# Kernel tuning notes

Hardware: AMD Instinct MI355X
Metric: run time of the kernel (lower is better)

Reference implementation:

```python
"""Two-layer YOCO-style hybrid decoder trunk.

Layer 1 (mixer A): macaron half-step SwiGLU -> causal multi-scale pooling mixer
(PoolFormer style, 4 channel groups, trailing windows 2/4/8/16) -> macaron
half-step SwiGLU. The stream after layer 1 is normed and projected once into a
shared K/V (keys get per-head RMS norm).
Layer 2 (mixer B): macaron half-step SwiGLU -> stick-breaking attention (own
query projection + per-head query RMS norm, reads the shared K/V, strictly
causal, no softmax, no positional encoding) -> macaron half-step SwiGLU.

Input  x: (BATCH, SEQ, D_MODEL) float32
Output   : (BATCH, SEQ, D_MODEL)
"""
import jax, jax.numpy as jnp
from jax import lax

D_MODEL = 1024
BATCH = 8
SEQ = 8192
DEPTH = 2

N_A = DEPTH // 2
N_B = DEPTH - N_A
N_HEADS = 16
HEAD_DIM = D_MODEL // N_HEADS
D_FF = 2816
POOL_WINDOWS = (2, 4, 8, 16)
N_POOL_GROUPS = len(POOL_WINDOWS)
GROUP_W = D_MODEL // N_POOL_GROUPS
Q_BLOCK = 128
RMS_EPS = 1e-6
FFN_RES_WEIGHT = 0.5


def rms_norm(x, g):
    xf = x.astype(jnp.float32)
    y = xf * lax.rsqrt(jnp.mean(xf * xf, axis=-1, keepdims=True) + RMS_EPS)
    return (y * g.astype(jnp.float32)).astype(x.dtype)


def swiglu(x, w_in, w_out):
    gate, up = jnp.split(x @ w_in, 2, axis=-1)
    return (jax.nn.silu(gate) * up) @ w_out


def pool_mixer(x, w_groups, scale):
    """Causal multi-scale pooling: per group trailing mean over window w minus
    the token itself, per-group linear map, per-channel scale.
    x: (B,S,D); w_groups: (4, GW, GW); scale: (D,)."""
    B, S, D = x.shape
    xf = x.astype(jnp.float32)
    cs = jnp.cumsum(xf, axis=1)
    pos = jnp.arange(S)
    outs = []
    for g, w in enumerate(POOL_WINDOWS):
        sl = slice(g * GROUP_W, (g + 1) * GROUP_W)
        c = cs[..., sl]
        prev = jnp.pad(c, ((0, 0), (w, 0), (0, 0)))[:, :S]
        cnt = jnp.minimum(pos + 1, w).astype(jnp.float32)[None, :, None]
        outs.append((c - prev) / cnt - xf[..., sl])
    p = jnp.stack(outs, axis=2).astype(x.dtype)
    y = jnp.einsum('bsgc,gcd->bsgd', p, w_groups).reshape(B, S, D)
    return y * scale


def stick_breaking_attention(q, k, v):
    """q,k,v: (B,H,S,hd). For t>s: logA[t,s] = logsig(z_ts) + sum_{s<j<t} logsig(-z_tj),
    z = q.k/sqrt(hd). Output o_t = sum_{s<t} A[t,s] v_s. Query blocks of 128;
    for each, key blocks are visited from the diagonal backwards carrying the
    running log-survival sum of later keys."""
    B, H, S, hd = q.shape
    nb = S // Q_BLOCK
    scale = hd ** -0.5
    q_blocks = q.reshape(B, H, nb, Q_BLOCK, hd).transpose(2, 0, 1, 3, 4)
    idx = jnp.arange(Q_BLOCK)

    def per_query_block(args):
        i, qi = args
        qi = qi.astype(jnp.float32) * scale
        q_pos = i * Q_BLOCK + idx

        def body(step, carry):
            o, surv = carry
            j = i - step
            kj = lax.dynamic_slice_in_dim(k, j * Q_BLOCK, Q_BLOCK, axis=2).astype(jnp.float32)
            vj = lax.dynamic_slice_in_dim(v, j * Q_BLOCK, Q_BLOCK, axis=2).astype(jnp.float32)
            z = jnp.einsum('bhqd,bhkd->bhqk', qi, kj)
            k_pos = j * Q_BLOCK + idx
            mask = k_pos[None, :] < q_pos[:, None]
            lneg = jnp.where(mask, jax.nn.log_sigmoid(-z), 0.0)
            csum = jnp.cumsum(lneg, axis=-1)
            row = csum[..., -1]
            suffix = row[..., None] - csum + surv[..., None]
            a = jnp.where(mask, jnp.exp(jax.nn.log_sigmoid(z) + suffix), 0.0)
            o = o + jnp.einsum('bhqk,bhkd->bhqd', a, vj)
            return o, surv + row

        o0 = jnp.zeros((B, H, Q_BLOCK, hd), jnp.float32)
        s0 = jnp.zeros((B, H, Q_BLOCK), jnp.float32)
        o, _ = lax.fori_loop(0, i + 1, body, (o0, s0))
        return o.astype(v.dtype)

    out = lax.map(per_query_block, (jnp.arange(nb), q_blocks))
    return out.transpose(1, 2, 0, 3, 4).reshape(B, H, S, hd)


def setup_inputs(seed: int = 0) -> dict:
    key = jax.random.key(seed)
    ks = jax.random.split(key, 20)
    f32 = jnp.float32
    D, F = D_MODEL, D_FF

    def nrm(k, shape, fan_in):
        return jax.random.normal(k, shape, f32) * (fan_in ** -0.5)

    def gain(k, shape):
        return 1.0 + 0.02 * jax.random.normal(k, shape, f32)

    return {
        "x": jax.random.normal(ks[0], (BATCH, SEQ, D), f32),
        "ffn1_norm": gain(ks[1], (DEPTH, D)),
        "ffn1_w_in": nrm(ks[2], (DEPTH, D, 2 * F), D),
        "ffn1_w_out": nrm(ks[3], (DEPTH, F, D), F),
        "ffn2_norm": gain(ks[4], (DEPTH, D)),
        "ffn2_w_in": nrm(ks[5], (DEPTH, D, 2 * F), D),
        "ffn2_w_out": nrm(ks[6], (DEPTH, F, D), F),
        "pool_norm": gain(ks[7], (N_A, D)),
        "pool_w": nrm(ks[8], (N_A, N_POOL_GROUPS, GROUP_W, GROUP_W), GROUP_W),
        "pool_scale": gain(ks[9], (N_A, D)),
        "kv_norm": gain(ks[10], (D,)),
        "w_kv": nrm(ks[11], (D, 2 * D), D),
        "k_gain": gain(ks[12], (HEAD_DIM,)),
        "attn_norm": gain(ks[13], (N_B, D)),
        "w_q": nrm(ks[14], (N_B, D, D), D),
        "q_gain": gain(ks[15], (N_B, HEAD_DIM)),
        "w_o": nrm(ks[16], (N_B, D, D), D),
    }


def reference(x, ffn1_norm, ffn1_w_in, ffn1_w_out, ffn2_norm, ffn2_w_in, ffn2_w_out,
              pool_norm, pool_w, pool_scale, kv_norm, w_kv, k_gain,
              attn_norm, w_q, q_gain, w_o):
    B, S, D = x.shape
    h = x
    k = None
    v = None
    for l in range(DEPTH):
        h = h + FFN_RES_WEIGHT * swiglu(rms_norm(h, ffn1_norm[l]), ffn1_w_in[l], ffn1_w_out[l])
        if l < N_A:
            h = h + pool_mixer(rms_norm(h, pool_norm[l]), pool_w[l], pool_scale[l])
        else:
            b = l - N_A
            q = (rms_norm(h, attn_norm[b]) @ w_q[b]).reshape(B, S, N_HEADS, HEAD_DIM)
            q = rms_norm(q, q_gain[b]).transpose(0, 2, 1, 3)
            o = stick_breaking_attention(q, k, v)
            h = h + o.transpose(0, 2, 1, 3).reshape(B, S, D) @ w_o[b]
        h = h + FFN_RES_WEIGHT * swiglu(rms_norm(h, ffn2_norm[l]), ffn2_w_in[l], ffn2_w_out[l])
        if l == N_A - 1:
            k_flat, v_flat = jnp.split(rms_norm(h, kv_norm) @ w_kv, 2, axis=-1)
            k = rms_norm(k_flat.reshape(B, S, N_HEADS, HEAD_DIM), k_gain).transpose(0, 2, 1, 3)
            v = v_flat.reshape(B, S, N_HEADS, HEAD_DIM).transpose(0, 2, 1, 3)
    return h
```

## Files before the change

kernel.hip:

```cpp
#include <hip/hip_runtime.h>
#include <hip/hip_cooperative_groups.h>
#include <cstdio>
#include <cstdint>
namespace cg = cooperative_groups;

#ifndef MK_SINGLE
#define MK_SINGLE 1
#endif

#ifndef MK_REP
#define MK_REP 99
#endif
#define LAS __attribute__((address_space(3)))
typedef unsigned short bf16_t;
typedef short bf16x8 __attribute__((ext_vector_type(8)));
typedef float f32x4 __attribute__((ext_vector_type(4)));
typedef float f32x16 __attribute__((ext_vector_type(16)));
typedef unsigned u32x4 __attribute__((ext_vector_type(4)));
typedef unsigned u32x2 __attribute__((ext_vector_type(2)));
typedef float f32x2_t __attribute__((ext_vector_type(2)));
typedef __bf16 bf16x2_t __attribute__((ext_vector_type(2)));

constexpr int DM = 1024, NB = 8, SEQ = 8192, M = NB * SEQ, NH = 16, HD = 64, FF = 2816, NIN = 2 * FF;
constexpr float EPS = 1e-6f;
constexpr float LOG2E = 1.4426950408889634f, LN2 = 0.6931471805599453f;

constexpr size_t MiB = 1u << 20;
constexpr size_t WS_SSA = 0, WS_SSB = 1 * MiB;
constexpr size_t WS_BAR = 2 * MiB;
constexpr size_t WS_WIN = 4 * MiB, WIN_BYTES = (size_t)NIN * DM * 2;
constexpr size_t WS_WOUT = 48 * MiB, WOUT_BYTES = (size_t)DM * FF * 2;
constexpr size_t WS_WK = 70 * MiB, WS_WV = 72 * MiB, WS_WQ = 74 * MiB, WS_WO = 76 * MiB, WS_WP = 78 * MiB;
constexpr size_t WS_HBA = 80 * MiB, WS_HBB = 208 * MiB;
constexpr size_t WS_HID = 336 * MiB;
constexpr size_t WS_K = 688 * MiB, WS_VT = 816 * MiB, WS_END = 944 * MiB;
static_assert(WS_WIN + 4 * WIN_BYTES <= WS_WOUT && WS_WOUT + 4 * WOUT_BYTES <= WS_WK, "ws map");
static_assert(WS_HID + (size_t)M * FF * 2 <= WS_K, "ws map");

constexpr int RING_BYTES = 131072, SCR_OFF = RING_BYTES, SS_OFF = RING_BYTES + 8192, LDS_BYTES = RING_BYTES + 16384;

__device__ __forceinline__ unsigned cvtpk(float lo, float hi) { f32x2_t v = {lo, hi}; bf16x2_t b = __builtin_convertvector(v, bf16x2_t); return __builtin_bit_cast(unsigned, b); }
__device__ __forceinline__ float rstd_from(const f32x4 s) { float a = s[0] + s[1], b = s[2] + s[3]; asm volatile("" : "+v"(a), "+v"(b));
    return __builtin_amdgcn_rsqf((a + b) * (1.0f / DM) + EPS); }

__device__ __forceinline__ f32x4 zero4() {
    typedef unsigned long long u64x2 __attribute__((ext_vector_type(2)));
    unsigned long long a, b; asm volatile("v_mov_b64 %0, 0\n\tv_mov_b64 %1, 0" : "=v"(a), "=v"(b));
    u64x2 v = {a, b}; return __builtin_bit_cast(f32x4, v);
}
namespace pg8 {
constexpr int BM = 256, BK = 64, HALF = 128, HTB = HALF * BK * 2, NXCD = 8, WGM = 8;
__device__ __forceinline__ int lds_byte(int r, int c) { const int st = (r >> 4) * 2 + (c >> 5), rr = r & 15, cc = c & 31, ob = rr * 64 + cc * 2; return st * 1024 + (ob ^ (((ob >> 9) & 1) << 5)); }
__device__ __forceinline__ void stage_rc(int b, int& R, int& C) { const int st = b / 1024, sb = b % 1024, swz = sb ^ (((sb >> 9) & 1) << 5); R = (st >> 1) * 16 + swz / 64; C = (st & 1) * 32 + (swz % 64) / 2; }
__device__ __forceinline__ int perm32(int rho) { const int n = rho >> 4, i = rho & 15; return 8 * (i >> 2) + 4 * n + (i & 3); }

struct Unit { int pm, pn; };
struct Gemm { const bf16_t* A; const bf16_t* Bt; int lda, ldb, K, a_pn_bytes; };

struct StaticOrder {
    int nM, nN, nwg, G, c, mode = 0;
    __device__ __forceinline__ void init(int nM_, int nN_, int G_, int c_) { nM = nM_; nN = nN_; nwg = nM * nN; G = G_; c = c_; }
    __device__ __forceinline__ bool next(int i, Unit& u) const {
        const long L = (long)i * G + c; if (L >= nwg) return false;
        int wgid = (int)L;
        if (mode == 1) {
            const int xcd = wgid & 7, p = wgid >> 3; int pml, pn;
            if (p < 640) { const int j = p >> 7, rem = p & 127, b = rem >> 5, k = rem & 31; pml = 8 * b + (k & 7); pn = 4 * j + (k >> 3); }
            else { const int pp = p - 640, b = pp >> 4, k = pp & 15; pml = 8 * b + (k & 7); pn = 20 + (k >> 3); }
            u.pm = 32 * xcd + pml; u.pn = pn; return true;
        } { const int q = nwg / NXCD, r = nwg % NXCD, xcd = wgid % NXCD, off = wgid / NXCD; wgid = (xcd < r ? xcd * (q + 1) : r * (q + 1) + (xcd - r) * q) + off; }
        const int nig = WGM * nN, gid = wgid / nig, fm = gid * WGM, gsz = (nM - fm) < WGM ? (nM - fm) : WGM;
        u.pm = fm + ((wgid % nig) % gsz); u.pn = (wgid % nig) / gsz; return true;
    }
};


struct EpiSwiGLU {
    static constexpr int SS_STAGE = 1;
    bf16_t* H; const float* ss4;
    __device__ __forceinline__ void operator()(const f32x4 (&acc)[2][2][4][2], const Unit& u, int wr, int wc, int fr, int fq, int tid, LAS float* scr, int sbuf) const {
        const int row0 = u.pm * BM + wr * 64 + fr, col0 = u.pn * 128 + wc * 32 + 8 * fq;
        f32x4 sv[2][4];
#pragma unroll
        for (int ai = 0; ai < 2; ++ai)
#pragma unroll
            for (int m = 0; m < 4; ++m) sv[ai][m] = *(const LAS f32x4*)((const LAS unsigned char*)scr + 8192 + sbuf * 4096 + (ai * HALF + wr * 64 + m * 16 + fr) * 16);
#pragma unroll
        for (int ai = 0; ai < 2; ++ai)
#pragma unroll
            for (int m = 0; m < 4; ++m) {
                const int row = row0 + ai * HALF + m * 16;
                const float rs = rstd_from(sv[ai][m]), rs2 = rs * (-LOG2E), irsq = __builtin_amdgcn_rcpf(rs * rs);
                float o[8];
#pragma unroll
                for (int n = 0; n < 2; ++n)
#pragma unroll
                    for (int p = 0; p < 2; ++p) {
                        const f32x2_t ag = {acc[ai][0][m][n][2 * p], acc[ai][0][m][n][2 * p + 1]}, au = {acc[ai][1][m][n][2 * p], acc[ai][1][m][n][2 * p + 1]};
                        const f32x2_t t = ag * rs2;
                        f32x2_t d; d.x = __builtin_amdgcn_exp2f(t.x); d.y = __builtin_amdgcn_exp2f(t.y); d = d * irsq + irsq;
                        f32x2_t r; r.x = __builtin_amdgcn_rcpf(d.x); r.y = __builtin_amdgcn_rcpf(d.y);
                        const f32x2_t res = (ag * au) * r;
                        o[n * 4 + 2 * p] = res.x; o[n * 4 + 2 * p + 1] = res.y;
                    }
                u32x4 w; w.x = cvtpk(o[0], o[1]); w.y = cvtpk(o[2], o[3]); w.z = cvtpk(o[4], o[5]); w.w = cvtpk(o[6], o[7]);
                *(u32x4*)(H + (size_t)row * FF + col0) = w;
            }
    }
};

__device__ __forceinline__ void unpack8v(const u32x4 p, f32x4& a, f32x4& b) {
    a[0] = __builtin_bit_cast(float, p[0] << 16); a[1] = __builtin_bit_cast(float, p[0] & 0xffff0000u); a[2] = __builtin_bit_cast(float, p[1] << 16); a[3] = __builtin_bit_cast(float, p[1] & 0xffff0000u);
    b[0] = __builtin_bit_cast(float, p[2] << 16); b[1] = __builtin_bit_cast(float, p[2] & 0xffff0000u); b[2] = __builtin_bit_cast(float, p[3] << 16); b[3] = __builtin_bit_cast(float, p[3] & 0xffff0000u);
}
template <bool FIN> struct EpiRes {
    static constexpr int SS_STAGE = 0;
    const bf16_t* res; bf16_t* outb; float* outf; float* ss4;
    __device__ __forceinline__ void operator()(const f32x4 (&acc)[2][2][4][2], const Unit& u, int wr, int wc, int fr, int fq, int tid, LAS float* scr, int sbuf) const {
        const int row0 = u.pm * BM + wr * 64 + fr, col0 = u.pn * BM + wc * 32 + 8 * fq;
        u32x4 rv[2][4][2];
#pragma unroll
        for (int ai = 0; ai < 2; ++ai)
#pragma unroll
            for (int m = 0; m < 4; ++m)
#pragma unroll
                for (int bj = 0; bj < 2; ++bj) rv[ai][m][bj] = *(const u32x4*)(res + (size_t)(row0 + ai * HALF + m * 16) * DM + col0 + bj * HALF);
        float s8[8];
#pragma unroll
        for (int ai = 0; ai < 2; ++ai) {
#pragma unroll
            for (int m = 0; m < 4; ++m) {
                const int row = row0 + ai * HALF + m * 16; f32x2_t sq = {0.f, 0.f};
#pragma unroll
                for (int bj = 0; bj < 2; ++bj) {
                    const size_t off = (size_t)row * DM + col0 + bj * HALF;
                    const u32x4 p = rv[ai][m][bj]; f32x2_t v[4];
#pragma unroll
                    for (int q = 0; q < 4; ++q) {
                        const f32x2_t r = {__builtin_bit_cast(float, p[q] << 16), __builtin_bit_cast(float, p[q] & 0xffff0000u)};
                        const f32x2_t a = {acc[ai][bj][m][q >> 1][2 * (q & 1)], acc[ai][bj][m][q >> 1][2 * (q & 1) + 1]};
                        v[q] = r + a; if (!FIN) sq = v[q] * v[q] + sq;
                    }
                    if (FIN) { *(f32x4*)(outf + off) = (f32x4){v[0].x, v[0].y, v[1].x, v[1].y}; *(f32x4*)(outf + off + 4) = (f32x4){v[2].x, v[2].y, v[3].x, v[3].y}; }
                    else { u32x4 w; w.x = cvtpk(v[0].x, v[0].y); w.y = cvtpk(v[1].x, v[1].y); w.z = cvtpk(v[2].x, v[2].y); w.w = cvtpk(v[3].x, v[3].y); *(u32x4*)(outb + off) = w; }
                }
                s8[ai * 4 + m] = sq.x + sq.y;
            }
        }
        if (!FIN) {
            float t8[8];
#pragma unroll
            for (int i = 0; i < 8; ++i) t8[i] = __shfl_xor(s8[i], 16);
#pragma unroll
            for (int i = 0; i < 8; ++i) s8[i] += t8[i];
#pragma unroll
            for (int i = 0; i < 8; ++i) t8[i] = __shfl_xor(s8[i], 32);
#pragma unroll
            for (int i = 0; i < 8; ++i) if (fq == 0) scr[((i >> 2) * HALF + wr * 64 + (i & 3) * 16 + fr) * 4 + wc] = s8[i] + t8[i];
            asm volatile("s_waitcnt lgkmcnt(0)" ::: "memory"); __builtin_amdgcn_s_barrier(); asm volatile("" ::: "memory");
            if (tid < 256) { const f32x4 p = *(const LAS f32x4*)(scr + tid * 4); ss4[(size_t)(u.pm * BM + tid) * 4 + u.pn] = (p[0] + p[1]) + (p[2] + p[3]); }
        }
    }
};

struct EpiHeadNorm {
    static constexpr int SS_STAGE = 1;
    bf16_t* O; const float* ss4; const float* gain; float oscale;
    __device__ __forceinline__ void operator()(const f32x4 (&acc)[2][2][4][2], const Unit& u, int wr, int wc, int fr, int fq, int tid, LAS float* scr, int sbuf) const {
        const int row0 = u.pm * BM + wr * 64 + fr, colh = (u.pn * 4 + wc) * 64 + 8 * fq;
        f32x4 gv[2][2];
#pragma unroll
        for (int bj = 0; bj < 2; ++bj)
#pragma unroll
            for (int n = 0; n < 2; ++n) gv[bj][n] = *(const f32x4*)(gain + 32 * bj + 8 * fq + 4 * n);
        f32x4 sv[2][4];
#pragma unroll
        for (int ai = 0; ai < 2; ++ai)
#pragma unroll
            for (int m = 0; m < 4; ++m) sv[ai][m] = *(const LAS f32x4*)((const LAS unsigned char*)scr + 8192 + sbuf * 4096 + (ai * HALF + wr * 64 + m * 16 + fr) * 16);
#pragma unroll
        for (int ai = 0; ai < 2; ++ai)
#pragma unroll
            for (int m = 0; m < 4; ++m) {
                const int row = row0 + ai * HALF + m * 16;
                const float rs = rstd_from(sv[ai][m]);
                f32x4 v[2][2]; float s = 0.f;
#pragma unroll
                for (int bj = 0; bj < 2; ++bj)
#pragma unroll
                    for (int n = 0; n < 2; ++n) { v[bj][n] = acc[ai][bj][m][n] * rs; const f32x4 x = v[bj][n]; s += (x[0] * x[0] + x[1] * x[1]) + (x[2] * x[2] + x[3] * x[3]); }
                s += __shfl_xor(s, 16); s += __shfl_xor(s, 32);
                const float hr = __builtin_amdgcn_rsqf(s * (1.0f / HD) + EPS) * oscale;
#pragma unroll
                for (int bj = 0; bj < 2; ++bj) {
                    const f32x4 a = v[bj][0] * gv[bj][0] * hr, b = v[bj][1] * gv[bj][1] * hr;
                    u32x4 w; w.x = cvtpk(a[0], a[1]); w.y = cvtpk(a[2], a[3]); w.z = cvtpk(b[0], b[1]); w.w = cvtpk(b[2], b[3]);
                    *(u32x4*)(O + (size_t)row * DM + colh + 32 * bj) = w;
                }
            }
    }
};

struct EpiVT {
    static constexpr int SS_STAGE = 2;
    bf16_t* VT; const float* ss4;
    __device__ __forceinline__ void operator()(const f32x4 (&acc)[2][2][4][2], const Unit& u, int wr, int wc, int fr, int fq, int tid, LAS float* scr, int sbuf) const {
        const int row0 = u.pm * BM + wr * 64 + fr, col0 = u.pn * BM + wc * 32 + 8 * fq;
        float rs[2][8];
#pragma unroll
        for (int bj = 0; bj < 2; ++bj)
#pragma unroll
            for (int j = 0; j < 8; ++j) rs[bj][j] = rstd_from(*(const LAS f32x4*)((const LAS unsigned char*)scr + 8192 + sbuf * 4096 + (bj * HALF + wc * 32 + 8 * fq + j) * 16));
#pragma unroll
        for (int ai = 0; ai < 2; ++ai)
#pragma unroll
            for (int m = 0; m < 4; ++m) {
                const int row = row0 + ai * HALF + m * 16;
#pragma unroll
                for (int bj = 0; bj < 2; ++bj) {
                    const f32x4 a = acc[ai][bj][m][0], b = acc[ai][bj][m][1];
                    u32x4 w; w.x = cvtpk(a[0] * rs[bj][0], a[1] * rs[bj][1]); w.y = cvtpk(a[2] * rs[bj][2], a[3] * rs[bj][3]);
                    w.z = cvtpk(b[0] * rs[bj][4], b[1] * rs[bj][5]); w.w = cvtpk(b[2] * rs[bj][6], b[3] * rs[bj][7]);
                    *(u32x4*)(VT + (size_t)row * M + col0 + bj * HALF) = w;
                }
            }
    }
};

template <class Epi>
__device__ __forceinline__ void gemm_phase(LAS unsigned char* lds, const Gemm g, const StaticOrder& S, const Epi& E, const int tid) {
    const int wid = __builtin_amdgcn_readfirstlane(tid >> 6), lane = tid & 63, wr = wid >> 2, wc = wid & 3, fr = lane & 15, fq = lane >> 4;
    const int K = g.K, nt = K / BK;
    unsigned voffA[2], voffB[2];
#pragma unroll
    for (int i = 0; i < 2; ++i) { int R, C; stage_rc(tid * 16 + i * 8192, R, C); const int Rb = (R & ~31) + perm32(R & 31);
        voffA[i] = (unsigned)(R * g.lda + C) * 2u; voffB[i] = (unsigned)(Rb * g.ldb + C) * 2u; }
    const size_t kstep = (size_t)(BK * 2);
    const size_t hstepA = (size_t)HALF * g.lda * 2, hstepB = (size_t)HALF * g.ldb * 2;
    const size_t tstepA = 2 * hstepA, tstepB = 2 * hstepB;
    const unsigned ldsw = (unsigned)wid * 1024u;
    const int aoff = lds_byte(wr * 64 + fr, fq * 8), boff = lds_byte(wc * 32 + fr, fq * 8);
#define PG8_SA(b, h) (((b) * 2 + (h)) * HTB)
#define PG8_SB(b, h) ((4 + (b) * 2 + (h)) * HTB)
#define PG8_STAGE(bufoff, gbase, voff) do { _Pragma("unroll") for (int _i = 0; _i < 2; ++_i) \
        __builtin_amdgcn_global_load_lds((const unsigned*)((const char*)(gbase) + (voff)[_i]), (LAS unsigned*)(lds + (bufoff) + ldsw + _i * 8192), 16, 0, 0); } while (0)
#define PG8_LDA(dst, b, h) do { _Pragma("unroll") for (int m = 0; m < 4; ++m) _Pragma("unroll") for (int k = 0; k < 2; ++k) dst[m][k] = *(const LAS bf16x8*)(lds + PG8_SA(b, h) + aoff + m * 2048 + k * 1024); } while (0)
#define PG8_LDB(dst, b, h) do { _Pragma("unroll") for (int n = 0; n < 2; ++n) _Pragma("unroll") for (int k = 0; k < 2; ++k) dst[n][k] = *(const LAS bf16x8*)(lds + PG8_SB(b, h) + boff + n * 2048 + k * 1024); } while (0)
#define PG8_MMA(ai, bj, At, Bt) do { __builtin_amdgcn_s_setprio(1); _Pragma("unroll") for (int m = 0; m < 4; ++m) _Pragma("unroll") for (int n = 0; n < 2; ++n) _Pragma("unroll") for (int k = 0; k < 2; ++k) \
        acc[ai][bj][m][n] = __builtin_amdgcn_mfma_f32_16x16x32_bf16(Bt[n][k], At[m][k], acc[ai][bj][m][n], 0, 0, 0); __builtin_amdgcn_s_setprio(0); } while (0)
#define PG8_WAIT_V(n) asm volatile("s_waitcnt vmcnt(" #n ")" ::: "memory")
#define PG8_WAIT_L(n) asm volatile("s_waitcnt lgkmcnt(" #n ")" ::: "memory")
#define PG8_BAR __builtin_amdgcn_s_barrier()
#define PG8_SCHED __builtin_amdgcn_sched_barrier(0)
    Unit cur, nxt; int ui = 0;
    if (!S.next(0, cur)) return;
#define PG8_SS_PREFETCH(U, BUF) do { if (Epi::SS_STAGE != 0 && wid < 4) { const char* sb_ = (const char*)E.ss4 + (size_t)((Epi::SS_STAGE == 2 ? (U).pn : (U).pm) * BM + wid * 64) * 16; \
        __builtin_amdgcn_global_load_lds((const unsigned*)(sb_ + (unsigned)lane * 16u), (LAS unsigned*)(lds + SS_OFF + (BUF) * 4096 + wid * 1024), 16, 0, 0); } } while (0)
    PG8_SS_PREFETCH(cur, 0);
    f32x4 acc[2][2][4][2];
#pragma unroll
    for (int a = 0; a < 2; ++a)
#pragma unroll
        for (int b = 0; b < 2; ++b)
#pragma unroll
            for (int m = 0; m < 4; ++m)
#pragma unroll
                for (int n = 0; n < 2; ++n) acc[a][b][m][n] = zero4();
    bf16x8 At[4][2], B0[2][2], B1[2][2];
    const char* cA = (const char*)g.A + (size_t)cur.pm * tstepA + (size_t)cur.pn * g.a_pn_bytes; const char* cB = (const char*)g.Bt + (size_t)cur.pn * tstepB;
    PG8_STAGE(PG8_SB(0, 0), cB, voffB); PG8_STAGE(PG8_SB(0, 1), cB + hstepB, voffB); PG8_STAGE(PG8_SA(0, 0), cA, voffA); PG8_STAGE(PG8_SA(0, 1), cA + hstepA, voffA);
    if (wr == 1) PG8_BAR;
    PG8_WAIT_V(2); PG8_BAR;
    PG8_STAGE(PG8_SB(1, 0), cB + kstep, voffB); PG8_STAGE(PG8_SA(1, 0), cA + kstep, voffA); PG8_STAGE(PG8_SB(1, 1), cB + hstepB + kstep, voffB);
    PG8_WAIT_V(6); PG8_BAR;
    for (;;) {
        const bool has_next = S.next(ui + 1, nxt);
        const char* nA = has_next ? (const char*)g.A + (size_t)nxt.pm * tstepA + (size_t)nxt.pn * g.a_pn_bytes : cA; const char* nB = has_next ? (const char*)g.Bt + (size_t)nxt.pn * tstepB : cB;
        for (int t = 0; t < nt; t += 2) {
            const bool last = (t == nt - 2);
            const char* a1 = cA + (size_t)(t + 1) * kstep;
            const char* a2 = last ? nA : cA + (size_t)(t + 2) * kstep; const char* b2 = last ? nB : cB + (size_t)(t + 2) * kstep;
            const char* a3 = a2 + kstep; const char* b3 = b2 + kstep;
            PG8_LDB(B0, 0, 0); PG8_LDB(B1, 0, 1); PG8_SCHED; PG8_LDA(At, 0, 0); PG8_STAGE(PG8_SA(1, 1), a1 + hstepA, voffA);
            PG8_WAIT_V(8); PG8_WAIT_L(0); PG8_BAR; PG8_MMA(0, 0, At, B0); PG8_MMA(0, 1, At, B1); PG8_BAR; PG8_SCHED;
            PG8_LDA(At, 0, 1); PG8_STAGE(PG8_SB(0, 0), b2, voffB); PG8_STAGE(PG8_SB(0, 1), b2 + hstepB, voffB); PG8_STAGE(PG8_SA(0, 0), a2, voffA);
            PG8_WAIT_V(8); PG8_WAIT_L(0); PG8_BAR; PG8_MMA(1, 0, At, B0); PG8_MMA(1, 1, At, B1); PG8_BAR; PG8_SCHED;
            PG8_LDB(B0, 1, 0); PG8_LDB(B1, 1, 1); PG8_SCHED; PG8_LDA(At, 1, 0); PG8_STAGE(PG8_SA(0, 1), a2 + hstepA, voffA);
            PG8_WAIT_V(8); PG8_WAIT_L(0); PG8_BAR; PG8_MMA(0, 0, At, B0); PG8_MMA(0, 1, At, B1); PG8_BAR; PG8_SCHED;
            PG8_LDA(At, 1, 1); PG8_STAGE(PG8_SB(1, 0), b3, voffB); PG8_STAGE(PG8_SB(1, 1), b3 + hstepB, voffB); PG8_STAGE(PG8_SA(1, 0), a3, voffA);
            PG8_WAIT_V(8); PG8_WAIT_L(0); PG8_BAR; PG8_MMA(1, 0, At, B0); PG8_MMA(1, 1, At, B1); PG8_BAR; PG8_SCHED;
        }
        if (wr == 0) PG8_BAR;
        E(acc, cur, wr, wc, fr, fq, tid, (LAS float*)(lds + 131072), ui & 1);
        if (!has_next) break;
        PG8_SS_PREFETCH(nxt, (ui + 1) & 1);
#pragma unroll
        for (int a = 0; a < 2; ++a)
#pragma unroll
            for (int b = 0; b < 2; ++b)
#pragma unroll
                for (int m = 0; m < 4; ++m)
#pragma unroll
                    for (int n = 0; n < 2; ++n) acc[a][b][m][n] = zero4();
        cur = nxt; cA = nA; cB = nB; ++ui;
        if (wr == 1) PG8_BAR;
    }
    PG8_WAIT_V(0);
    PG8_BAR;
#undef PG8_SA
#undef PG8_SB
#undef PG8_STAGE
#undef PG8_LDA
#undef PG8_LDB
#undef PG8_MMA
#undef PG8_WAIT_V
#undef PG8_WAIT_L
#undef PG8_BAR
#undef PG8_SCHED
#undef PG8_SS_PREFETCH
}
}

__device__ __forceinline__ void tr_item(const float* W, int ldn, int k0, int n0, const float* gk, const float* cs, bf16_t* WT, int ldk, int drow0, LAS float* scr, int lane, float mul = 1.f) {
    const int n = lane & 31, kh = lane >> 5;
    const float csn = (cs ? cs[n0 + n] : 1.f) * mul;
    float wv[32];
#pragma unroll
    for (int i = 0; i < 32; ++i) wv[i] = W[(size_t)(k0 + 2 * i + kh) * ldn + n0 + n];
#pragma unroll
    for (int i = 0; i < 32; ++i) { const int kk = 2 * i + kh; const float gg = gk ? gk[k0 + kk] : 1.f; scr[kk * 33 + n] = wv[i] * gg * csn; }
    asm volatile("s_waitcnt lgkmcnt(0)" ::: "memory");
    const int c = lane & 7;
#pragma unroll
    for (int j = 0; j < 4; ++j) { const int nn = (lane >> 3) + 8 * j; const LAS float* s = scr + (8 * c) * 33 + nn;
        u32x4 o; o.x = cvtpk(s[0 * 33], s[1 * 33]); o.y = cvtpk(s[2 * 33], s[3 * 33]); o.z = cvtpk(s[4 * 33], s[5 * 33]); o.w = cvtpk(s[6 * 33], s[7 * 33]);
        *(u32x4*)(WT + (size_t)(drow0 + nn) * ldk + k0 + 8 * c) = o; }
    asm volatile("s_waitcnt lgkmcnt(0)" ::: "memory");
}

struct Args { const float* in[17]; float* out; unsigned char* ws; int st_lo, st_hi; };

typedef const __attribute__((address_space(4))) Args* KArgs;
__device__ __forceinline__ KArgs get_args() { const __attribute__((address_space(4))) void* p = (const __attribute__((address_space(4))) void*)__builtin_amdgcn_kernarg_segment_ptr(); asm volatile("" : "+s"(p)); return (KArgs)p; }
__device__ __forceinline__ void prep_phase(KArgs ap, LAS unsigned char* lds, int gw, int NGW, int wave, int lane) {
    LAS float* scr = (LAS float*)(lds + wave * 16384);
    unsigned char* ws = ap->ws;
    constexpr int I_IN = (DM / 64) * (NIN / 32);
    constexpr int I_OUT = (FF / 64) * (DM / 32);
    constexpr int I_SQ = (DM / 64) * (DM / 32);
    constexpr int I_P = 4 * (256 / 64) * (256 / 32);
    constexpr int NITEMS = 4 * I_IN + 4 * I_OUT + 4 * I_SQ + I_P;
    for (int it = gw; it < NITEMS; it += NGW) {
        int r = it;
        if (r < 4 * I_IN) {
            const int f = r / I_IN; r -= f * I_IN; const int l = f >> 1;
            const float* W = ap->in[(f & 1) ? 5 : 2] + (size_t)l * DM * NIN; const float* gk = ap->in[(f & 1) ? 4 : 1] + l * DM;
            const int nblk = NIN / 32, kb = r / nblk, db = r % nblk, R = 32 * db, pn = R >> 8, bj = (R >> 7) & 1, j = R & 127;
            tr_item(W, NIN, 64 * kb, bj * FF + 128 * pn + j, gk, nullptr, (bf16_t*)(ws + WS_WIN + f * WIN_BYTES), DM, R, scr, lane);
            continue;
        }
        r -= 4 * I_IN;
        if (r < 4 * I_OUT) {
            const int f = r / I_OUT; r -= f * I_OUT; const int l = f >> 1;
            const float* W = ap->in[(f & 1) ? 6 : 3] + (size_t)l * FF * DM;
            const int nblk = DM / 32, kb = r / nblk, db = r % nblk;
            tr_item(W, DM, 64 * kb, 32 * db, nullptr, nullptr, (bf16_t*)(ws + WS_WOUT + f * WOUT_BYTES), FF, 32 * db, scr, lane, 0.5f);
            continue;
        }
        r -= 4 * I_OUT;
        if (r < 4 * I_SQ) {
            const int q = r / I_SQ; r -= q * I_SQ; const int kb = r / 32, db = r % 32, R = 32 * db;
            const int srcp = (R & ~255) + 64 * ((R >> 5) & 3) + 32 * ((R >> 7) & 1);
            if (q == 0)      tr_item(ap->in[11], 2 * DM, 64 * kb, srcp, ap->in[10], nullptr, (bf16_t*)(ws + WS_WK), DM, R, scr, lane);
            else if (q == 1) tr_item(ap->in[11], 2 * DM, 64 * kb, DM + R, ap->in[10], nullptr, (bf16_t*)(ws + WS_WV), DM, R, scr, lane);
            else if (q == 2) tr_item(ap->in[14], DM, 64 * kb, srcp, ap->in[13], nullptr, (bf16_t*)(ws + WS_WQ), DM, R, scr, lane);
            else             tr_item(ap->in[16], DM, 64 * kb, R, nullptr, nullptr, (bf16_t*)(ws + WS_WO), DM, R, scr, lane);
            continue;
        }
        r -= 4 * I_SQ;
        { const int gI = r / 32; r -= gI * 32; const int kb = r / 8, db = r % 8;
          tr_item(ap->in[8] + (size_t)gI * 65536, 256, 64 * kb, 32 * db, ap->in[7] + gI * 256, ap->in[9] + gI * 256, (bf16_t*)(ws + WS_WP) + (size_t)gI * 65536, 256, 32 * db, scr, lane); }
    }
    const float* x = ap->in[0]; bf16_t* xb = (bf16_t*)(ws + WS_HBA); float* ss = (float*)(ws + WS_SSA);
    for (int m0 = gw * 4; m0 < M; m0 += NGW * 4) {
        f32x4 v[4][4]; float sq[4];
#pragma unroll
        for (int rr = 0; rr < 4; ++rr) { const f32x4* xr = (const f32x4*)(x + (size_t)(m0 + rr) * DM) + lane;
#pragma unroll
            for (int j = 0; j < 4; ++j) v[rr][j] = xr[64 * j]; }
#pragma unroll
        for (int rr = 0; rr < 4; ++rr) { float s = 0.f;
#pragma unroll
            for (int j = 0; j < 4; ++j) s += (v[rr][j][0] * v[rr][j][0] + v[rr][j][1] * v[rr][j][1]) + (v[rr][j][2] * v[rr][j][2] + v[rr][j][3] * v[rr][j][3]);
            sq[rr] = s; }
#pragma unroll
        for (int o = 1; o < 64; o <<= 1) {
#pragma unroll
            for (int rr = 0; rr < 4; ++rr) sq[rr] += __shfl_xor(sq[rr], o); }
#pragma unroll
        for (int rr = 0; rr < 4; ++rr) { u32x2* o8 = (u32x2*)(xb + (size_t)(m0 + rr) * DM) + lane;
#pragma unroll
            for (int j = 0; j < 4; ++j) { u32x2 w; w.x = cvtpk(v[rr][j][0], v[rr][j][1]); w.y = cvtpk(v[rr][j][2], v[rr][j][3]); o8[64 * j] = w; }
            if (lane == 0) *(f32x4*)(ss + (size_t)(m0 + rr) * 4) = (f32x4){sq[rr], 0.f, 0.f, 0.f}; }
    }
}

__device__ __forceinline__ void unpack8(const u32x4 p, float (&f)[8]) {
#pragma unroll
    for (int i = 0; i < 4; ++i) { f[2 * i] = __builtin_bit_cast(float, p[i] << 16); f[2 * i + 1] = __builtin_bit_cast(float, p[i] & 0xffff0000u); }
}
__device__ __forceinline__ void pool_in_phase(const bf16_t* __restrict__ hb, const float* __restrict__ ss4, bf16_t* __restrict__ P, int gw, int NGW, int lane) {
    const int NITEMS = (M / 32) * 2;
    for (int it = gw; it < NITEMS; it += NGW) {
        const int chunk = it >> 1, strip = it & 1, t0 = chunk * 32, pos0 = t0 & (SEQ - 1);
        float rs = 0.f;
        if (lane < 48 && pos0 + lane - 16 >= 0) rs = rstd_from(*(const f32x4*)(ss4 + (size_t)(t0 - 16 + lane) * 4));
        const int c0 = strip * 512 + lane * 8, w = 2 << (c0 >> 8);
        float S[8];
#pragma unroll
        for (int e = 0; e < 8; ++e) S[e] = 0.f;
#pragma unroll
        for (int j = 1; j <= 16; ++j) {
            const float rj = __shfl(rs, 16 - j);
            if (j <= w && pos0 - j >= 0) { float f[8]; unpack8(*(const u32x4*)(hb + (size_t)(t0 - j) * DM + c0), f);
#pragma unroll
                for (int e = 0; e < 8; ++e) S[e] += f[e] * rj; }
        }
        for (int ib = 0; ib < 4; ++ib) {
            u32x4 xn[8], xo[8];
#pragma unroll
            for (int k = 0; k < 8; ++k) { const int i = ib * 8 + k, t = t0 + i; const bool has = (pos0 + i >= w);
                xn[k] = *(const u32x4*)(hb + (size_t)t * DM + c0); xo[k] = *(const u32x4*)(hb + (size_t)(has ? t - w : t) * DM + c0); }
#pragma unroll
            for (int k = 0; k < 8; ++k) {
                const int i = ib * 8 + k, t = t0 + i, pos = pos0 + i;
                const float rt = __shfl(rs, 16 + i); float ro = __shfl(rs, 16 + i - w); ro = (pos >= w) ? ro : 0.f;
                float xs[8], f[8]; unpack8(xn[k], xs); unpack8(xo[k], f);
#pragma unroll
                for (int e = 0; e < 8; ++e) { xs[e] *= rt; S[e] += xs[e]; S[e] -= f[e] * ro; }
                const int cnt = (pos + 1 < w) ? pos + 1 : w; const float ic = 1.0f / (float)cnt;
                u32x4 o; o.x = cvtpk(S[0] * ic - xs[0], S[1] * ic - xs[1]); o.y = cvtpk(S[2] * ic - xs[2], S[3] * ic - xs[3]);
                o.z = cvtpk(S[4] * ic - xs[4], S[5] * ic - xs[5]); o.w = cvtpk(S[6] * ic - xs[6], S[7] * ic - xs[7]);
                *(u32x4*)(P + (size_t)t * DM + c0) = o;
            }
        }
    }
}

__device__ __forceinline__ float xchg32(float v, int hi) {
    const unsigned u = __builtin_bit_cast(unsigned, v);
    const auto r = __builtin_amdgcn_permlane32_swap(u, u, false, false);
    return __builtin_bit_cast(float, hi ? r[0] : r[1]);
}
template <bool MASK>
__device__ __forceinline__ void sb_tile(const f32x16& Sx, float& carry, int hi, int qlim, bf16x8 (&pf)[2]) {
    float L[16];
#pragma unroll
    for (int r = 0; r < 16; ++r) {
        const float z = Sx[r];
        const float e = __builtin_amdgcn_exp2f(-__builtin_fabsf(z));
        const float sp = __builtin_fmaf(0.5f, z, __builtin_fmaf(0.5f, __builtin_fabsf(z), __builtin_amdgcn_logf(1.0f + e)));
        if (MASK) { const int kk = 16 * (r >> 3) + 8 * hi + (r & 7); L[r] = (kk < qlim) ? -sp : 0.f; } else L[r] = -sp;
    }
    float suf[16];
    suf[7] = L[7]; suf[15] = L[15];
#pragma unroll
    for (int r = 6; r >= 0; --r) { suf[r] = L[r] + suf[r + 1]; suf[8 + r] = L[8 + r] + suf[9 + r]; }
    const float T0 = suf[0], T1 = suf[8];
    const float T0p = xchg32(T0, hi), T1p = xchg32(T1, hi);
    const float offB = carry + (hi == 0 ? T1p : 0.f);
    const float offA = carry + T1 + T1p + (hi == 0 ? T0p : 0.f);
    float Av[16];
#pragma unroll
    for (int r = 0; r < 16; ++r) {
        const float p = __builtin_amdgcn_exp2f(Sx[r] + (suf[r] + (r < 8 ? offA : offB)));
        if (MASK) { const int kk = 16 * (r >> 3) + 8 * hi + (r & 7); Av[r] = (kk < qlim) ? p : 0.f; } else Av[r] = p;
    }
    carry += (T0 + T1) + (T0p + T1p);
#pragma unroll
    for (int s = 0; s < 2; ++s) { u32x4 w; w.x = cvtpk(Av[8 * s], Av[8 * s + 1]); w.y = cvtpk(Av[8 * s + 2], Av[8 * s + 3]); w.z = cvtpk(Av[8 * s + 4], Av[8 * s + 5]); w.w = cvtpk(Av[8 * s + 6], Av[8 * s + 7]);
        pf[s] = __builtin_bit_cast(bf16x8, w); }
}
__device__ __forceinline__ void attn_phase(const bf16_t* Q, const bf16_t* Kb, const bf16_t* VT, bf16_t* O, LAS unsigned char* lds, int bx, int G, int tid) {
    const int lane = tid & 63, w = __builtin_amdgcn_readfirstlane(tid >> 6);
    const int ql = lane & 31, hi = lane >> 5;
    const int kperm = (ql & 0x13) | ((ql & 4) << 1) | ((ql & 8) >> 1);
    constexpr float THR = -110.0f * LOG2E;
    constexpr int NITEMS = NB * NH * (SEQ / 256);
    const int per = (NITEMS + G - 1) / G;
    const int it_end = (bx + 1) * per < NITEMS ? (bx + 1) * per : NITEMS;
    for (int it = bx * per; it < it_end; ++it) {
        const int bh = it >> 5, qblk = it & 31, b = bh >> 4, h = bh & 15;
        const int win0 = qblk * 256 - 256;
        __syncthreads();
        {
#pragma unroll
            for (int i = 0; i < 8; ++i) {
                const int slot = w * 64 + i * 8 + (lane >> 3), c = (lane & 7) ^ ((slot >> 1) & 7);
                int kpos = win0 + slot; kpos = kpos < 0 ? 0 : kpos;
                __builtin_amdgcn_global_load_lds((const unsigned*)(Kb + ((size_t)b * SEQ + kpos) * DM + h * 64 + c * 8), (LAS unsigned*)(lds + (w * 64 + i * 8) * 128), 16, 0, 0);
            }
#pragma unroll
            for (int i = 0; i < 8; ++i) {
                const int d = w * 8 + i, kc = lane ^ (d & 15);
                int kpos = win0 + 8 * kc; kpos = kpos < 0 ? 0 : kpos;
                __builtin_amdgcn_global_load_lds((const unsigned*)(VT + (size_t)(h * 64 + d) * M + (size_t)b * SEQ + kpos), (LAS unsigned*)(lds + 65536 + d * 1024), 16, 0, 0);
            }
        }
        const int qb = qblk * 8 + w;
        const size_t tok0 = (size_t)b * SEQ + (size_t)qb * 32;
        const bf16_t* qptr = Q + (tok0 + ql) * DM + h * 64 + 8 * hi;
        bf16x8 qf[4];
#pragma unroll
        for (int ks = 0; ks < 4; ++ks) qf[ks] = *(const bf16x8*)(qptr + 16 * ks);
        asm volatile("s_waitcnt vmcnt(0)" ::: "memory");
        __syncthreads();
        f32x16 o0, o1;
#pragma unroll
        for (int r = 0; r < 16; ++r) { o0[r] = 0.f; o1[r] = 0.f; }
        float carry = 0.f;
        const bf16_t* kbase = Kb + ((size_t)b * SEQ + kperm) * DM + h * 64 + 8 * hi;
        const bf16_t* vbase = VT + (size_t)(h * 64 + ql) * M + (size_t)b * SEQ + 8 * hi;
        for (int kt = qb; kt >= 0; --kt) {
            bf16x8 kf[4], vf[2][2];
            const int kr = kt * 32 - win0;
            if (kr >= 0) {
                const int ksl = kr + kperm, sw = (ksl >> 1) & 7;
                const LAS unsigned char* kl = lds + ksl * 128;
#pragma unroll
                for (int ks = 0; ks < 4; ++ks) kf[ks] = *(const LAS bf16x8*)(kl + (((2 * ks + hi) ^ sw) << 4));
                const int kc0 = (kr >> 3) + hi;
#pragma unroll
                for (int dh = 0; dh < 2; ++dh)
#pragma unroll
                    for (int s = 0; s < 2; ++s) vf[dh][s] = *(const LAS bf16x8*)(lds + 65536 + (dh * 32 + ql) * 1024 + (((kc0 + 2 * s) ^ (ql & 15)) << 4));
            } else {
                const bf16_t* kp = kbase + (size_t)kt * 32 * DM; const bf16_t* vp = vbase + kt * 32;
#pragma unroll
                for (int ks = 0; ks < 4; ++ks) kf[ks] = *(const bf16x8*)(kp + 16 * ks);
#pragma unroll
                for (int dh = 0; dh < 2; ++dh)
#pragma unroll
                    for (int s = 0; s < 2; ++s) vf[dh][s] = *(const bf16x8*)(vp + (size_t)dh * 32 * M + 16 * s);
            }
            f32x16 Sx;
#pragma unroll
            for (int r = 0; r < 16; ++r) Sx[r] = 0.f;
#pragma unroll
            for (int ks = 0; ks < 4; ++ks) Sx = __builtin_amdgcn_mfma_f32_32x32x16_bf16(kf[ks], qf[ks], Sx, 0, 0, 0);
            bf16x8 pf[2];
            if (kt == qb) sb_tile<true>(Sx, carry, hi, ql, pf); else sb_tile<false>(Sx, carry, hi, 0, pf);
#pragma unroll
            for (int s = 0; s < 2; ++s) { o0 = __builtin_amdgcn_mfma_f32_32x32x16_bf16(vf[0][s], pf[s], o0, 0, 0, 0); o1 = __builtin_amdgcn_mfma_f32_32x32x16_bf16(vf[1][s], pf[s], o1, 0, 0, 0); }
            if (__ballot(carry > THR) == 0ull) break;
        }
        bf16_t* op = O + (tok0 + ql) * DM + h * 64 + 4 * hi;
#pragma unroll
        for (int r4 = 0; r4 < 4; ++r4) {
            u32x2 w0; w0.x = cvtpk(o0[4 * r4], o0[4 * r4 + 1]); w0.y = cvtpk(o0[4 * r4 + 2], o0[4 * r4 + 3]);
            u32x2 w1; w1.x = cvtpk(o1[4 * r4], o1[4 * r4 + 1]); w1.y = cvtpk(o1[4 * r4 + 2], o1[4 * r4 + 3]);
            *(u32x2*)(op + 8 * r4) = w0; *(u32x2*)(op + 32 + 8 * r4) = w1;
        }
    }
    __syncthreads();
}

#define XB_TMO      128
#define XB_XCNT(j)  (256  + 64 * (j))
#define XB_XSUB(j)  (1280 + 64 * (j))
#define XB_XGEN(j)  (2304 + 64 * (j))
#define XB_TOP      3328
#define XB_TOPGEN   3392
#define XCD_BAR_WORDS 3456
#define XB_SPIN_CAP (1u << 18)

__device__ __forceinline__ unsigned xb_ld(unsigned* p)              { return __hip_atomic_load(p, __ATOMIC_RELAXED, __HIP_MEMORY_SCOPE_AGENT); }
__device__ __forceinline__ unsigned xb_add(unsigned* p, unsigned v) { return __hip_atomic_fetch_add(p, v, __ATOMIC_RELAXED, __HIP_MEMORY_SCOPE_AGENT); }
__device__ __forceinline__ unsigned xb_xcc_id() { return (unsigned)__builtin_amdgcn_s_getreg((3 << 11) | 20) & 0xFu; }
#define XB_SPIN(cond, bar) do { unsigned _sp = 0; while (cond) { __builtin_amdgcn_s_sleep(1); \
    if ((++_sp & 255u) == 0u) { if (xb_ld(&(bar)[XB_TMO])) break; if (_sp > XB_SPIN_CAP) { atomicAdd(&(bar)[XB_TMO], 1u); break; } } } } while (0)

struct XcdBarrier {
    unsigned* bar; unsigned x;
    volatile LAS unsigned* st;
};

__device__ __forceinline__ XcdBarrier xcd_barrier_post(unsigned* bar, volatile LAS unsigned* st) {
    XcdBarrier b; b.bar = bar; b.x = xb_xcc_id(); b.st = st;
    if (threadIdx.x == 0) (void)xb_add(&bar[XB_XCNT(b.x)], 1u);
    return b;
}
__device__ __forceinline__ void xcd_barrier_complete(unsigned* bar, unsigned x, unsigned& nloc, unsigned& nx) {
    const unsigned G = gridDim.x * gridDim.y * gridDim.z;
    unsigned sum, cnt, mine, sp = 0u;
    for (;;) {
        sum = 0u; cnt = 0u; mine = 0u;
#pragma unroll
        for (unsigned j = 0; j < 16; ++j) { const unsigned c = xb_ld(&bar[XB_XCNT(j)]); sum += c; cnt += (c > 0u) ? 1u : 0u; mine = (j == x) ? c : mine; }
        if (sum == G) break;
        __builtin_amdgcn_s_sleep(1);
        if ((++sp & 255u) == 0u) { if (xb_ld(&bar[XB_TMO])) break; if (sp > XB_SPIN_CAP) { atomicAdd(&bar[XB_TMO], 1u); break; } }
    }
    nloc = mine > 0u ? mine : 1u; nx = cnt > 0u ? cnt : 1u;
}

__device__ __forceinline__ void xcd_barrier(const XcdBarrier& b) {
    asm volatile("s_waitcnt vmcnt(0)" ::: "memory");
    __syncthreads();
    if (threadIdx.x == 0) {
        unsigned* bar = b.bar;
        __builtin_amdgcn_s_waitcnt(0);
        unsigned nloc = b.st[0], nx = b.st[1];
        if (nloc == 0u) { xcd_barrier_complete(bar, b.x, nloc, nx); b.st[0] = nloc; b.st[1] = nx; }
        const unsigned old = xb_add(&bar[XB_XSUB(b.x)], 1u);
        const unsigned gen = old / nloc;
        if (old + 1u == (gen + 1u) * nloc) {
            __builtin_amdgcn_fence(__ATOMIC_RELEASE, "agent");
            asm volatile("s_waitcnt vmcnt(0)" ::: "memory");
            const unsigned og = xb_add(&bar[XB_TOP], 1u);
            const unsigned tg = og / nx;
            if (og + 1u == (tg + 1u) * nx) xb_add(&bar[XB_TOPGEN], 1u);
            else XB_SPIN(xb_ld(&bar[XB_TOPGEN]) == tg, bar);
            __builtin_amdgcn_fence(__ATOMIC_ACQUIRE, "agent");
            xb_add(&bar[XB_XGEN(b.x)], 1u);
            asm volatile("s_waitcnt vmcnt(0)" ::: "memory");
        } else {
            XB_SPIN(xb_ld(&bar[XB_XGEN(b.x)]) == gen, bar);
            __builtin_amdgcn_fence(__ATOMIC_ACQUIRE, "agent");
            asm volatile("s_waitcnt vmcnt(0)" ::: "memory");
        }
    }
    __syncthreads();
}

constexpr int NSTEPS = 16;
__global__ void __launch_bounds__(512, 2) yoco_fwd(Args a_unused) {
    extern __shared__ __attribute__((aligned(16))) unsigned char lds_raw[];
    LAS unsigned char* lds = (LAS unsigned char*)lds_raw;
    const int st_lo = get_args()->st_lo, st_hi = get_args()->st_hi;
    volatile LAS unsigned* MISC = (volatile LAS unsigned*)(lds + RING_BYTES + 4096);
    if (threadIdx.x < 8) MISC[threadIdx.x] = 0u;
    __syncthreads();
    if (st_hi - st_lo > 1 && blockIdx.x == 0) {
        unsigned* bw = (unsigned*)(get_args()->ws + WS_BAR);
        for (int i = threadIdx.x; i < XCD_BAR_WORDS; i += 512) bw[i] = 0u;
    }
    for (int sti = st_lo; sti < st_hi; ++sti) {
        const int st = (sti <= MK_REP) ? sti : sti - 1;
        KArgs ap = get_args();
        unsigned char* ws = ap->ws;
        int tid = threadIdx.x; asm volatile("" : "+v"(tid));
        const int lane = tid & 63, wave = __builtin_amdgcn_readfirstlane(tid >> 6);
        const int G = gridDim.x, bx = blockIdx.x;
        const int gw = bx * 8 + wave, NGW = G * 8;
        if (st == 0) {
            prep_phase(ap, lds, gw, NGW, wave, lane);
        } else if (st == 3) {
            pool_in_phase((const bf16_t*)(ws + WS_HBB), (const float*)(ws + WS_SSB), (bf16_t*)(ws + WS_HBA), gw, NGW, lane);
        } else if (st == 12) {
            attn_phase((const bf16_t*)(ws + WS_HBB), (const bf16_t*)(ws + WS_K), (const bf16_t*)(ws + WS_VT), (bf16_t*)(ws + WS_HID), lds, bx, G, tid);
        } else if (st == 1 || st == 5 || st == 9 || st == 14) {
            const int f = (st == 1) ? 0 : (st == 5) ? 1 : (st == 9) ? 2 : 3;
            const bool useA = (st == 1 || st == 5);
            pg8::Gemm g{(const bf16_t*)(ws + (useA ? WS_HBA : WS_HBB)), (const bf16_t*)(ws + WS_WIN + f * WIN_BYTES), DM, DM, DM, 0};
            pg8::StaticOrder S; S.init(M / 256, NIN / 256, G, bx); S.mode = 1;
            pg8::EpiSwiGLU E{(bf16_t*)(ws + WS_HID), (const float*)(ws + (useA ? WS_SSA : WS_SSB))};
            pg8::gemm_phase(lds, g, S, E, tid);
        } else if (st == 7 || st == 11) {
            const bool isK = (st == 7);
            pg8::Gemm g{(const bf16_t*)(ws + (isK ? WS_HBB : WS_HBA)), (const bf16_t*)(ws + (isK ? WS_WK : WS_WQ)), DM, DM, DM, 0};
            pg8::StaticOrder S; S.init(M / 256, DM / 256, G, bx);
            pg8::EpiHeadNorm E{(bf16_t*)(ws + (isK ? WS_K : WS_HBB)), (const float*)(ws + (isK ? WS_SSB : WS_SSA)), ap->in[isK ? 12 : 15], isK ? 1.0f : 0.125f * LOG2E};
            pg8::gemm_phase(lds, g, S, E, tid);
        } else if (st == 8) {
            pg8::Gemm g{(const bf16_t*)(ws + WS_WV), (const bf16_t*)(ws + WS_HBB), DM, DM, DM, 0};
            pg8::StaticOrder S; S.init(DM / 256, M / 256, G, bx);
            pg8::EpiVT E{(bf16_t*)(ws + WS_VT), (const float*)(ws + WS_SSB)};
            pg8::gemm_phase(lds, g, S, E, tid);
        } else {
            const bool isP = (st == 4), isO = (st == 13), isF = !(isP || isO);
            const int f = (st == 2) ? 0 : (st == 6) ? 1 : (st == 10) ? 2 : 3;
            const bf16_t* gA = (const bf16_t*)(ws + ((isF || isO) ? WS_HID : WS_HBA));
            const bf16_t* gB = (const bf16_t*)(ws + (isP ? WS_WP : isO ? WS_WO : WS_WOUT + f * WOUT_BYTES));
            const int lda = isF ? FF : DM, ldb = isP ? 256 : isO ? DM : FF;
            pg8::Gemm g{gA, gB, lda, ldb, ldb, isP ? 512 : 0};
            const bool toA = (st == 4 || st == 10);
            pg8::StaticOrder S; S.init(M / 256, DM / 256, G, bx);
            const bf16_t* resp = (const bf16_t*)(ws + ((toA || st == 15) ? WS_HBB : WS_HBA));
            if (st == 15) { pg8::EpiRes<true> E{resp, nullptr, ap->out, nullptr}; pg8::gemm_phase(lds, g, S, E, tid); }
            else { pg8::EpiRes<false> E{resp, (bf16_t*)(ws + (toA ? WS_HBA : WS_HBB)), nullptr, (float*)(ws + (toA ? WS_SSA : WS_SSB))}; pg8::gemm_phase(lds, g, S, E, tid); }
        }
        if (sti + 1 < st_hi && st != 7 && st != 8) {
            if (sti == st_lo) { cg::this_grid().sync(); (void)xcd_barrier_post((unsigned*)(ws + WS_BAR), MISC); }
            else { XcdBarrier xb; xb.bar = (unsigned*)(ws + WS_BAR); xb.x = xb_xcc_id(); xb.st = MISC; xcd_barrier(xb); }
        }
    }
}

extern "C" void kernel_launch(void* const* d_in, const int* in_sizes, int n_in, void* d_out, int out_size, void* d_ws, size_t ws_size, hipStream_t stream) {
    static int grid = 0;
    if (grid == 0) {
        if (n_in != 17 || out_size != M * DM || ws_size < WS_END) { fprintf(stderr, "kernel_launch: unexpected shapes (n_in %d out %d ws %zu)\n", n_in, out_size, ws_size); grid = -1; return; }
        int dev = 0, cus = 0, per_cu = 0;
        hipGetDevice(&dev);
        hipDeviceGetAttribute(&cus, hipDeviceAttributeMultiprocessorCount, dev);
        hipFuncSetAttribute((const void*)yoco_fwd, hipFuncAttributeMaxDynamicSharedMemorySize, LDS_BYTES);
        hipOccupancyMaxActiveBlocksPerMultiprocessor(&per_cu, (const void*)yoco_fwd, 512, LDS_BYTES);
        (void)hipGetLastError();
        if (per_cu < 1) per_cu = 1;
        grid = cus * per_cu;
    }
    if (grid < 0) return;
    Args a{};
    for (int i = 0; i < 17; ++i) a.in[i] = (const float*)d_in[i];
    a.out = (float*)d_out; a.ws = (unsigned char*)d_ws;
#if MK_SINGLE
    a.st_lo = 0; a.st_hi = NSTEPS + (MK_REP < NSTEPS ? 1 : 0);
    void* args[] = {&a};
    hipError_t e = hipLaunchCooperativeKernel((const void*)yoco_fwd, dim3(grid), dim3(512), args, LDS_BYTES, stream);
    if (e != hipSuccess) fprintf(stderr, "cooperative launch failed: %s (grid %d)\n", hipGetErrorString(e), grid);
#else
    for (int st = 0; st < NSTEPS; ++st) {
        a.st_lo = st; a.st_hi = st + 1;
        hipLaunchKernelGGL(yoco_fwd, dim3(grid), dim3(512), LDS_BYTES, stream, a);
    }
#endif
}
```

Before: 5.104 ms.

## Add XCD-aware tile orderings for N=1024 GEMMs and streamline head-norm epilogue

Adds two static tile-ordering modes that map workgroup IDs to output tiles per XCD. Mode 3 groups 8 M-tiles by 4 N-tiles within each XCD and is used for the K/Q projection and the residual GEMMs. Mode 4 is used for the transposed V GEMM. The aim is better L2 reuse of A/B panels within each XCD's cache. The head-norm epilogue now computes the head sum of squares from the raw accumulators and applies the row rstd algebraically, so the squares no longer wait on the rescale, and it batches the shuffles across rows. A fast reciprocal replaces a division in the pooling phase. The hard-coded orderings assume a fixed grid and tile count (1024 tiles), and the reordered norm changes rounding slightly.

```diff
diff --git a/kernel.hip b/kernel.hip
--- a/kernel.hip
+++ b/kernel.hip
@@ -63,6 +63,12 @@
     __device__ __forceinline__ bool next(int i, Unit& u) const {
         const long L = (long)i * G + c; if (L >= nwg) return false;
         int wgid = (int)L;
+        if (mode == 3) {
+            const int w2 = (wgid & 7) * 128 + (wgid >> 3), r32 = w2 & 31; u.pm = (w2 >> 5) * 8 + (r32 & 7); u.pn = r32 >> 3; return true;
+        }
+        if (mode == 4) {
+            const int w2 = (wgid & 7) * 128 + (wgid >> 3); u.pm = w2 & 3; u.pn = w2 >> 2; return true;
+        }
         if (mode == 1) {
             const int xcd = wgid & 7, p = wgid >> 3; int pml, pn;
             if (p < 640) { const int j = p >> 7, rem = p & 127, b = rem >> 5, k = rem & 31; pml = 8 * b + (k & 7); pn = 4 * j + (k >> 3); }
@@ -173,27 +179,31 @@
         for (int bj = 0; bj < 2; ++bj)
 #pragma unroll
             for (int n = 0; n < 2; ++n) gv[bj][n] = *(const f32x4*)(gain + 32 * bj + 8 * fq + 4 * n);
-        f32x4 sv[2][4];
+        float s8[8], rs8[8];
 #pragma unroll
         for (int ai = 0; ai < 2; ++ai)
 #pragma unroll
-            for (int m = 0; m < 4; ++m) sv[ai][m] = *(const LAS f32x4*)((const LAS unsigned char*)scr + 8192 + sbuf * 4096 + (ai * HALF + wr * 64 + m * 16 + fr) * 16);
+            for (int m = 0; m < 4; ++m) {
+                rs8[ai * 4 + m] = rstd_from(*(const LAS f32x4*)((const LAS unsigned char*)scr + 8192 + sbuf * 4096 + (ai * HALF + wr * 64 + m * 16 + fr) * 16));
+                f32x4 q = acc[ai][0][m][0] * acc[ai][0][m][0]; q = acc[ai][0][m][1] * acc[ai][0][m][1] + q; q = acc[ai][1][m][0] * acc[ai][1][m][0] + q; q = acc[ai][1][m][1] * acc[ai][1][m][1] + q;
+                s8[ai * 4 + m] = (q[0] + q[1]) + (q[2] + q[3]);
+            }
+        float t8[8];
+#pragma unroll
+        for (int i = 0; i < 8; ++i) t8[i] = __shfl_xor(s8[i], 16);
+#pragma unroll
+        for (int i = 0; i < 8; ++i) s8[i] += t8[i];
+#pragma unroll
+        for (int i = 0; i < 8; ++i) t8[i] = __shfl_xor(s8[i], 32);
 #pragma unroll
         for (int ai = 0; ai < 2; ++ai)
 #pragma unroll
             for (int m = 0; m < 4; ++m) {
-                const int row = row0 + ai * HALF + m * 16;
-                const float rs = rstd_from(sv[ai][m]);
-                f32x4 v[2][2]; float s = 0.f;
-#pragma unroll
-                for (int bj = 0; bj < 2; ++bj)
-#pragma unroll
-                    for (int n = 0; n < 2; ++n) { v[bj][n] = acc[ai][bj][m][n] * rs; const f32x4 x = v[bj][n]; s += (x[0] * x[0] + x[1] * x[1]) + (x[2] * x[2] + x[3] * x[3]); }
-                s += __shfl_xor(s, 16); s += __shfl_xor(s, 32);
-                const float hr = __builtin_amdgcn_rsqf(s * (1.0f / HD) + EPS) * oscale;
+                const int i = ai * 4 + m, row = row0 + ai * HALF + m * 16;
+                const float rs = rs8[i], hr = rs * __builtin_amdgcn_rsqf((s8[i] + t8[i]) * (rs * rs) * (1.0f / HD) + EPS) * oscale;
 #pragma unroll
                 for (int bj = 0; bj < 2; ++bj) {
-                    const f32x4 a = v[bj][0] * gv[bj][0] * hr, b = v[bj][1] * gv[bj][1] * hr;
+                    const f32x4 a = acc[ai][bj][m][0] * gv[bj][0] * hr, b = acc[ai][bj][m][1] * gv[bj][1] * hr;
                     u32x4 w; w.x = cvtpk(a[0], a[1]); w.y = cvtpk(a[2], a[3]); w.z = cvtpk(b[0], b[1]); w.w = cvtpk(b[2], b[3]);
                     *(u32x4*)(O + (size_t)row * DM + colh + 32 * bj) = w;
                 }
@@ -438,7 +448,7 @@
                 float xs[8], f[8]; unpack8(xn[k], xs); unpack8(xo[k], f);
 #pragma unroll
                 for (int e = 0; e < 8; ++e) { xs[e] *= rt; S[e] += xs[e]; S[e] -= f[e] * ro; }
-                const int cnt = (pos + 1 < w) ? pos + 1 : w; const float ic = 1.0f / (float)cnt;
+                const int cnt = (pos + 1 < w) ? pos + 1 : w; const float ic = __builtin_amdgcn_rcpf((float)cnt);
                 u32x4 o; o.x = cvtpk(S[0] * ic - xs[0], S[1] * ic - xs[1]); o.y = cvtpk(S[2] * ic - xs[2], S[3] * ic - xs[3]);
                 o.z = cvtpk(S[4] * ic - xs[4], S[5] * ic - xs[5]); o.w = cvtpk(S[6] * ic - xs[6], S[7] * ic - xs[7]);
                 *(u32x4*)(P + (size_t)t * DM + c0) = o;
@@ -669,12 +679,12 @@
         } else if (st == 7 || st == 11) {
             const bool isK = (st == 7);
             pg8::Gemm g{(const bf16_t*)(ws + (isK ? WS_HBB : WS_HBA)), (const bf16_t*)(ws + (isK ? WS_WK : WS_WQ)), DM, DM, DM, 0};
-            pg8::StaticOrder S; S.init(M / 256, DM / 256, G, bx);
+            pg8::StaticOrder S; S.init(M / 256, DM / 256, G, bx); S.mode = 3;
             pg8::EpiHeadNorm E{(bf16_t*)(ws + (isK ? WS_K : WS_HBB)), (const float*)(ws + (isK ? WS_SSB : WS_SSA)), ap->in[isK ? 12 : 15], isK ? 1.0f : 0.125f * LOG2E};
             pg8::gemm_phase(lds, g, S, E, tid);
         } else if (st == 8) {
             pg8::Gemm g{(const bf16_t*)(ws + WS_WV), (const bf16_t*)(ws + WS_HBB), DM, DM, DM, 0};
-            pg8::StaticOrder S; S.init(DM / 256, M / 256, G, bx);
+            pg8::StaticOrder S; S.init(DM / 256, M / 256, G, bx); S.mode = 4;
             pg8::EpiVT E{(bf16_t*)(ws + WS_VT), (const float*)(ws + WS_SSB)};
             pg8::gemm_phase(lds, g, S, E, tid);
         } else {
@@ -685,7 +695,7 @@
             const int lda = isF ? FF : DM, ldb = isP ? 256 : isO ? DM : FF;
             pg8::Gemm g{gA, gB, lda, ldb, ldb, isP ? 512 : 0};
             const bool toA = (st == 4 || st == 10);
-            pg8::StaticOrder S; S.init(M / 256, DM / 256, G, bx);
+            pg8::StaticOrder S; S.init(M / 256, DM / 256, G, bx); S.mode = 3;
             const bf16_t* resp = (const bf16_t*)(ws + ((toA || st == 15) ? WS_HBB : WS_HBA));
             if (st == 15) { pg8::EpiRes<true> E{resp, nullptr, ap->out, nullptr}; pg8::gemm_phase(lds, g, S, E, tid); }
             else { pg8::EpiRes<false> E{resp, (bf16_t*)(ws + (toA ? WS_HBA : WS_HBB)), nullptr, (float*)(ws + (toA ? WS_SSA : WS_SSB))}; pg8::gemm_phase(lds, g, S, E, tid); }
```

New measurement: 5.095 ms, median of 2. Within noise of the previous version (-0.2%).
